# Kernel optimization log

Hardware: AMD Instinct MI355X
Metric: run time of the kernel (lower is better)

Reference implementation:

```python
import jax, jax.numpy as jnp
from jax import lax

D_MODEL = 2048
BATCH = 2
SEQ = 4096
DEPTH = 2
DEC_BATCH = 32
DEC_SEQ = 32
PAST_LEN = 2048

CHUNK = 64
N_MIXERS = 2
N_A_LAYERS = (DEPTH + 1) // 2
N_B_LAYERS = DEPTH // 2
HGRN_HEADS = 16
HGRN_DK = D_MODEL // HGRN_HEADS
HGRN_DV = D_MODEL // HGRN_HEADS
HGRN_QW = HGRN_HEADS * HGRN_DK
HGRN_VW = HGRN_HEADS * HGRN_DV
ATT_HEADS = 16
ATT_HEAD_DIM = D_MODEL // ATT_HEADS
N_PREV_CHUNKS = 8
BAND = N_PREV_CHUNKS * CHUNK
MAX_BACK = 2 * CHUNK
REL_ROWS = MAX_BACK + CHUNK
D_FF = 5632
CONV_W = 3
EPS = 1e-6


def rms_norm(x, g):
    xf = x.astype(jnp.float32)
    y = xf * lax.rsqrt(jnp.mean(xf * xf, axis=-1, keepdims=True) + EPS)
    return (y * g.astype(jnp.float32)).astype(x.dtype)


def gla_scan(q, k, v, log_f, S0):
    B, L, H, _ = q.shape
    blk = min(CHUNK, L)
    nb = L // blk

    def to_blocks(t):
        return t.astype(jnp.float32).reshape(B, nb, blk, H, t.shape[-1]).transpose(1, 0, 3, 2, 4)

    causal = jnp.tril(jnp.ones((blk, blk), dtype=bool))

    def step(S, inp):
        qc, kc, vc, gc = inp
        b = jnp.cumsum(gc, axis=2)
        diff = b[:, :, :, None, :] - b[:, :, None, :, :]
        decay = jnp.exp(jnp.where(causal[:, :, None], diff, -jnp.inf))
        scores = jnp.einsum('bhtsk,bhsk->bhts', qc[:, :, :, None, :] * decay, kc)
        o = (jnp.einsum('bhts,bhsv->bhtv', scores, vc)
             + jnp.einsum('bhtk,bhkv->bhtv', qc * jnp.exp(b), S))
        b_end = b[:, :, -1:, :]
        S = (jnp.exp(b_end[:, :, 0, :])[..., None] * S
             + jnp.einsum('bhsk,bhsv->bhkv', kc * jnp.exp(b_end - b), vc))
        return S, o

    S, o = lax.scan(step, S0.astype(jnp.float32), (to_blocks(q), to_blocks(k), to_blocks(v), to_blocks(log_f)))
    o = o.transpose(1, 0, 3, 2, 4).reshape(B, L, H, v.shape[-1])
    return o.astype(q.dtype), S.astype(S0.dtype)


def hgrn2_mixer(h, S0, w_in, lb, norm_o, w_o):
    B, L, _ = h.shape
    proj = h @ w_in
    q = proj[..., :HGRN_QW].reshape(B, L, HGRN_HEADS, HGRN_DK)
    fz = proj[..., HGRN_QW:2 * HGRN_QW].reshape(B, L, HGRN_HEADS, HGRN_DK).astype(jnp.float32)
    iv = proj[..., 2 * HGRN_QW:2 * HGRN_QW + HGRN_VW].reshape(B, L, HGRN_HEADS, HGRN_DV)
    g = proj[..., 2 * HGRN_QW + HGRN_VW:].reshape(B, L, HGRN_HEADS, HGRN_DV)
    lbh = lb.reshape(HGRN_HEADS, HGRN_DK)
    log_f = jnp.log(lbh + (1.0 - lbh) * jax.nn.sigmoid(fz))
    k = (1.0 - lbh) * jax.nn.sigmoid(-fz)
    o, S = gla_scan(q, k, iv, log_f, S0)
    o = rms_norm(o, norm_o) * jax.nn.silu(g)
    return o.reshape(B, L, HGRN_VW) @ w_o, S


def attn_project(h, w_qkv, q_norm, k_norm):
    B, L, _ = h.shape
    proj = h @ w_qkv
    q = proj[..., :D_MODEL].reshape(B, L, ATT_HEADS, ATT_HEAD_DIM)
    k = proj[..., D_MODEL:2 * D_MODEL].reshape(B, L, ATT_HEADS, ATT_HEAD_DIM)
    v = proj[..., 2 * D_MODEL:].reshape(B, L, ATT_HEADS, ATT_HEAD_DIM)
    return rms_norm(q, q_norm), rms_norm(k, k_norm), v


def band_attend(q, k, v, q_pos, k_pos, rel_bias):
    s = jnp.einsum('bnqhd,bnkhd->bnhqk', q, k).astype(jnp.float32) * (ATT_HEAD_DIM ** -0.5)
    rel = k_pos[:, None, :] - q_pos[:, :, None]
    idx = jnp.clip(rel, -MAX_BACK, CHUNK - 1) + MAX_BACK
    bias = jnp.transpose(rel_bias.astype(jnp.float32)[idx], (0, 3, 1, 2))
    q_chunk = (q_pos // CHUNK)[:, :, None]
    k_chunk = (k_pos // CHUNK)[:, None, :]
    valid = (k_pos[:, None, :] >= 0) & (k_chunk <= q_chunk) & (k_chunk >= q_chunk - N_PREV_CHUNKS)
    s = jnp.where(valid[None, :, None], s + bias[None], -jnp.inf)
    p = jax.nn.softmax(s, axis=-1).astype(v.dtype)
    return jnp.einsum('bnhqk,bnkhd->bnqhd', p, v)


def band_attn_prompt(h, w_qkv, q_norm, k_norm, rel_bias, w_o):
    B, L, _ = h.shape
    q, k, v = attn_project(h, w_qkv, q_norm, k_norm)
    nc = L // CHUNK
    pad = ((0, 0), (BAND, 0), (0, 0), (0, 0))
    idx = (jnp.arange(nc) * CHUNK)[:, None] + jnp.arange(BAND + CHUNK)[None, :]
    kb = jnp.pad(k, pad)[:, idx]
    vb = jnp.pad(v, pad)[:, idx]
    q_pos = jnp.arange(L).reshape(nc, CHUNK)
    o = band_attend(q.reshape(B, nc, CHUNK, ATT_HEADS, ATT_HEAD_DIM), kb, vb, q_pos, idx - BAND, rel_bias)
    keep = min(BAND, L)
    return o.reshape(B, L, D_MODEL) @ w_o, k[:, L - keep:], v[:, L - keep:]


def band_attn_sample(h, cache_k, cache_v, w_qkv, q_norm, k_norm, rel_bias, w_o):
    B, L, _ = h.shape
    q, k, v = attn_project(h, w_qkv, q_norm, k_norm)
    r = cache_k.shape[1]
    k_all = jnp.concatenate([cache_k.astype(k.dtype), k], axis=1)[:, None]
    v_all = jnp.concatenate([cache_v.astype(v.dtype), v], axis=1)[:, None]
    k_pos = jnp.arange(PAST_LEN - r, PAST_LEN + L)[None]
    q_pos = (PAST_LEN + jnp.arange(L))[None]
    o = band_attend(q[:, None], k_all, v_all, q_pos, k_pos, rel_bias)
    return o.reshape(B, L, D_MODEL) @ w_o, k, v


def conv_ffn(h, conv_state, w_in, conv_w, conv_b, w_down):
    L = h.shape[1]
    up = h @ w_in
    u = up[..., :D_FF]
    gate = up[..., D_FF:]
    u_ext = jnp.concatenate([conv_state.astype(u.dtype), u], axis=1)
    c = conv_b
    for j in range(CONV_W):
        c = c + u_ext[:, j:j + L] * conv_w[j]
    return (jax.nn.silu(c) * gate) @ w_down, u_ext[:, -(CONV_W - 1):]


def setup_inputs(seed: int = 0) -> dict:
    key = jax.random.key(seed)
    ks = jax.random.split(key, 24)

    def nrm(k, shape, scale):
        return jax.random.normal(k, shape, jnp.float32) * scale

    band_rows = min(BAND, PAST_LEN)
    return {
        "x_prompt": nrm(ks[0], (BATCH, SEQ, D_MODEL), 1.0),
        "x_sample": nrm(ks[1], (DEC_BATCH, DEC_SEQ, D_MODEL), 1.0),
        "state_a_S": nrm(ks[2], (N_A_LAYERS, DEC_BATCH, HGRN_HEADS, HGRN_DK, HGRN_DV), 0.5),
        "cache_b_k": nrm(ks[3], (N_B_LAYERS, DEC_BATCH, band_rows, ATT_HEADS, ATT_HEAD_DIM), 1.0),
        "cache_b_v": nrm(ks[4], (N_B_LAYERS, DEC_BATCH, band_rows, ATT_HEADS, ATT_HEAD_DIM), 1.0),
        "state_ffn_conv": nrm(ks[5], (DEPTH, DEC_BATCH, CONV_W - 1, D_FF), 1.0),
        "norm_mix": 1.0 + nrm(ks[6], (DEPTH, D_MODEL), 0.02),
        "norm_ffn": 1.0 + nrm(ks[7], (DEPTH, D_MODEL), 0.02),
        "a_w_in": nrm(ks[8], (N_A_LAYERS, D_MODEL, 2 * HGRN_QW + 2 * HGRN_VW), D_MODEL ** -0.5),
        "a_gamma_lb": nrm(ks[9], (DEPTH + 1, HGRN_QW), 1.0),
        "a_norm_o": 1.0 + nrm(ks[10], (N_A_LAYERS, HGRN_DV), 0.02),
        "a_w_o": nrm(ks[11], (N_A_LAYERS, HGRN_VW, D_MODEL), HGRN_VW ** -0.5),
        "b_w_qkv": nrm(ks[12], (N_B_LAYERS, D_MODEL, 3 * D_MODEL), D_MODEL ** -0.5),
        "b_q_norm": 1.0 + nrm(ks[13], (N_B_LAYERS, ATT_HEAD_DIM), 0.02),
        "b_k_norm": 1.0 + nrm(ks[14], (N_B_LAYERS, ATT_HEAD_DIM), 0.02),
        "b_rel_bias": nrm(ks[15], (N_B_LAYERS, REL_ROWS, ATT_HEADS), 0.1),
        "b_w_o": nrm(ks[16], (N_B_LAYERS, D_MODEL, D_MODEL), D_MODEL ** -0.5),
        "f_w_in": nrm(ks[17], (DEPTH, D_MODEL, 2 * D_FF), D_MODEL ** -0.5),
        "f_conv_w": nrm(ks[18], (DEPTH, CONV_W, D_FF), CONV_W ** -0.5),
        "f_conv_b": nrm(ks[19], (DEPTH, D_FF), 0.02),
        "f_w_down": nrm(ks[20], (DEPTH, D_FF, D_MODEL), D_FF ** -0.5),
    }


def reference(x_prompt, x_sample, state_a_S, cache_b_k, cache_b_v, state_ffn_conv,
              norm_mix, norm_ffn, a_w_in, a_gamma_lb, a_norm_o, a_w_o,
              b_w_qkv, b_q_norm, b_k_norm, b_rel_bias, b_w_o,
              f_w_in, f_conv_w, f_conv_b, f_w_down):
    lb_all = jnp.cumsum(jax.nn.softmax(a_gamma_lb.astype(jnp.float32), axis=0), axis=0)
    xp, xs = x_prompt, x_sample
    B = x_prompt.shape[0]
    a_Sp, a_Ss, b_kp, b_vp, b_ks, b_vs, f_cp, f_cs = [], [], [], [], [], [], [], []
    for i in range(DEPTH):
        j = i // N_MIXERS
        hp = rms_norm(xp, norm_mix[i])
        hs = rms_norm(xs, norm_mix[i])
        if i % N_MIXERS == 0:
            S_zero = jnp.zeros((B, HGRN_HEADS, HGRN_DK, HGRN_DV), jnp.float32)
            yp, Sp = hgrn2_mixer(hp, S_zero, a_w_in[j], lb_all[i], a_norm_o[j], a_w_o[j])
            ys, Ss = hgrn2_mixer(hs, state_a_S[j], a_w_in[j], lb_all[i], a_norm_o[j], a_w_o[j])
            a_Sp.append(Sp)
            a_Ss.append(Ss)
        else:
            yp, kp, vp = band_attn_prompt(hp, b_w_qkv[j], b_q_norm[j], b_k_norm[j], b_rel_bias[j], b_w_o[j])
            ys, ks_, vs_ = band_attn_sample(hs, cache_b_k[j], cache_b_v[j], b_w_qkv[j], b_q_norm[j],
                                            b_k_norm[j], b_rel_bias[j], b_w_o[j])
            b_kp.append(kp)
            b_vp.append(vp)
            b_ks.append(ks_)
            b_vs.append(vs_)
        xp = xp + yp
        xs = xs + ys
        conv_zero = jnp.zeros((B, CONV_W - 1, D_FF), xp.dtype)
        fp, cp = conv_ffn(rms_norm(xp, norm_ffn[i]), conv_zero, f_w_in[i], f_conv_w[i], f_conv_b[i], f_w_down[i])
        fs, cs = conv_ffn(rms_norm(xs, norm_ffn[i]), state_ffn_conv[i], f_w_in[i], f_conv_w[i], f_conv_b[i], f_w_down[i])
        xp = xp + fp
        xs = xs + fs
        f_cp.append(cp)
        f_cs.append(cs)
    return (xp, xs, jnp.stack(a_Sp), jnp.stack(a_Ss), jnp.stack(b_kp), jnp.stack(b_vp),
            jnp.stack(b_ks), jnp.stack(b_vs), jnp.stack(f_cp), jnp.stack(f_cs))
```

## Files before the change

kernel.hip:

```cpp
#include <hip/hip_runtime.h>
#include <hip/hip_cooperative_groups.h>
#include <cstdio>
#include <cstdint>
namespace cg = cooperative_groups;

#define DI __device__ __forceinline__
#define LAS __attribute__((address_space(3)))
#define GAS __attribute__((address_space(1)))
typedef unsigned short bf16;
typedef short bf16x8 __attribute__((ext_vector_type(8)));
typedef float f32x2 __attribute__((ext_vector_type(2)));
typedef float f32x4 __attribute__((ext_vector_type(4)));
typedef float f32x16 __attribute__((ext_vector_type(16)));
typedef unsigned u32x2 __attribute__((ext_vector_type(2)));
typedef unsigned u32x4 __attribute__((ext_vector_type(4)));
typedef __bf16 bf16x2_t __attribute__((ext_vector_type(2)));

#ifndef EN_MASK
#define EN_MASK 0xffffu
#endif
#ifndef REP_MASK
#define REP_MASK 0
#endif
#ifndef MK_N_LAUNCHES
#define MK_N_LAUNCHES 1
#endif

constexpr int D = 2048, TP = 8192, TS = 1024, T = TP + TS, SEQ = 4096, NH = 16, HD = 128, FF = 5632;
constexpr int NQKV = 3 * D, NWIN = 4 * D, NUP = 2 * FF;
constexpr int SROWS = 544;
constexpr float EPS = 1e-6f;
constexpr int NWAVES = 8, NTHR = 512;
constexpr int LDS_BYTES = 147456;

constexpr size_t MiB = 1u << 20;
constexpr size_t WS_WINA = 0, WS_WOA = 32 * MiB, WS_WQKV = 40 * MiB, WS_WOB = 64 * MiB, WS_FIN0 = 72 * MiB, WS_FIN1 = 116 * MiB, WS_FDN0 = 160 * MiB, WS_FDN1 = 182 * MiB;
constexpr size_t WS_LB = 204 * MiB, WS_HB = 205 * MiB, WS_QB = 241 * MiB, WS_MIX = 277 * MiB;
constexpr size_t WS_LOGF = WS_MIX, WS_VB = WS_MIX + 72 * MiB, WS_SG = WS_MIX + 108 * MiB, WS_OI = WS_MIX + 144 * MiB, WS_LOCAL = WS_MIX + 216 * MiB, WS_DEC = WS_MIX + 376 * MiB;
constexpr size_t WS_QKV = WS_MIX, WS_KN = WS_MIX + 108 * MiB, WS_KS = WS_MIX + 140 * MiB, WS_VT = WS_MIX + 208 * MiB, WS_VTS = WS_MIX + 240 * MiB;
constexpr size_t WS_UP = WS_MIX, WS_ACT = WS_MIX + 198 * MiB;
constexpr size_t WS_PART = WS_MIX + 300 * MiB;
constexpr size_t WS_BAR = WS_LB + 64 * 1024;
constexpr size_t WS_END = WS_MIX + 378 * MiB;

constexpr size_t O_YP = 0, O_YS = O_YP + (size_t)TP * D, O_SP = O_YS + (size_t)TS * D, O_SS = O_SP + 2 * 16 * 128 * 128, O_KP = O_SS + 32 * 16 * 128 * 128,
                 O_VP = O_KP + 2 * 512 * 2048, O_KSM = O_VP + 2 * 512 * 2048, O_VSM = O_KSM + 32 * 32 * 2048, O_CP = O_VSM + 32 * 32 * 2048, O_CS = O_CP + 2 * 2 * 2 * FF,
                 O_END = O_CS + 2 * 32 * 2 * FF;

struct Params {
    const float* x_prompt; const float* x_sample; const float* state_a_S; const float* cache_k; const float* cache_v; const float* conv_state;
    const float* norm_mix; const float* norm_ffn; const float* a_w_in; const float* a_gamma; const float* a_norm_o; const float* a_w_o;
    const float* b_w_qkv; const float* b_q_norm; const float* b_k_norm; const float* b_rel_bias; const float* b_w_o;
    const float* f_w_in; const float* f_conv_w; const float* f_conv_b; const float* f_w_down;
    float* out; unsigned char* ws; int ph_lo, ph_hi;
};

DI unsigned pk2(float lo, float hi) { f32x2 v = {lo, hi}; return __builtin_bit_cast(unsigned, __builtin_convertvector(v, bf16x2_t)); }
DI bf16 f2bf(float f) { return (bf16)(pk2(f, 0.f) & 0xffffu); }
DI float bflo(unsigned p) { return __uint_as_float(p << 16); }
DI float bfhi(unsigned p) { return __uint_as_float(p & 0xffff0000u); }
DI float wave_sum(float v) {
#pragma unroll
    for (int o = 1; o < 64; o <<= 1) v += __shfl_xor(v, o);
    return v;
}
DI float fexp(float x) { return __builtin_amdgcn_exp2f(x * 1.4426950408889634f); }
DI float fsigmoid(float z) { return __builtin_amdgcn_rcpf(1.f + fexp(-z)); }
DI float fsilu(float z) { return z * __builtin_amdgcn_rcpf(1.f + fexp(-z)); }
DI float flog(float x) { return __builtin_amdgcn_logf(x) * 0.6931471805599453f; }
DI int crow(int reg, int h) { return (reg & 3) + 8 * (reg >> 2) + 4 * h; }
#define MFMA32(a, b, c) __builtin_amdgcn_mfma_f32_32x32x16_bf16((a), (b), (c), 0, 0, 0)

namespace pg8 {
constexpr int BM = 256, BK = 64, HALF = 128, HTB = HALF * BK * 2, STAGE_BYTES = 8 * HTB, NXCD = 8, WGM = 8;
// ... 220 lines not shown
                    for (int n = 0; n < 2; ++n) acc[a][b][m][n] = (f32x4){0.f, 0.f, 0.f, 0.f};
        cur = nxt; cA = nA; cB = nB; ++ui;
    }
    PG8_WAIT_V(0);
    if (wr == 0) PG8_BAR;
    PG8_BAR;
#undef PG8_SA
#undef PG8_SB
#undef PG8_STAGE
#undef PG8_LDA
#undef PG8_LDB
#undef PG8_MMA
#undef PG8_WAIT_V
#undef PG8_WAIT_L
#undef PG8_BAR
#undef PG8_SCHED
}
}

struct Frame {
    Params p; LAS unsigned char* lds; int tid, lane, wave, G, bid;
    bf16 *WinA, *WoA, *Wqkv, *WoB, *Fin0, *Fin1, *Fdn0, *Fdn1;
    float* LB; bf16 *HB, *QB;
    float* LOGF; bf16 *VB, *SG; float *OI, *LOCAL, *DEC;
    bf16 *QKV, *KN, *KS, *VT, *VTS, *UP, *ACT;
};

DI void transpose_item(const float* __restrict__ W, int K, int N, bf16* __restrict__ WT, LAS float* scr, int item, int lane, const bool ilv = false) {
    const int nblk = N / 64, kb = item / nblk, nb = item % nblk, k0 = 64 * kb, n0 = 64 * nb;
    const int lr = lane >> 4, lc = (lane & 15) * 4;
    f32x4 v[16];
    const float* src = W + (size_t)(k0 + lr) * N + n0 + lc;
#pragma unroll
    for (int i = 0; i < 16; ++i) v[i] = *(const f32x4*)(src + (size_t)(4 * i) * N);
#pragma unroll
    for (int i = 0; i < 16; ++i) { LAS float* d = scr + (4 * i + lr) * 65 + lc; d[0] = v[i].x; d[1] = v[i].y; d[2] = v[i].z; d[3] = v[i].w; }
    asm volatile("s_waitcnt lgkmcnt(0)" ::: "memory");
    const int c = lane & 7;
#pragma unroll
    for (int j = 0; j < 8; ++j) { const int n = (lane >> 3) + 8 * j; const LAS float* s = scr + (8 * c) * 65 + n;
        u32x4 o; o.x = pk2(s[0 * 65], s[1 * 65]); o.y = pk2(s[2 * 65], s[3 * 65]); o.z = pk2(s[4 * 65], s[5 * 65]); o.w = pk2(s[6 * 65], s[7 * 65]);
        int nd = n0 + n; if (ilv) nd = (nd < FF) ? (((nd >> 7) << 8) + (nd & 127)) : ((((nd - FF) >> 7) << 8) + 128 + ((nd - FF) & 127));
        *(u32x4*)(WT + (size_t)nd * K + k0 + 8 * c) = o; }
    asm volatile("s_waitcnt lgkmcnt(0)" ::: "memory");
}
DI void rms_row(const float* __restrict__ xrow, const float* __restrict__ g, bf16* __restrict__ orow, int lane, const float* __restrict__ part, float* __restrict__ xdst) {
    const f32x4* xr = (const f32x4*)xrow + lane; const f32x4* gr = (const f32x4*)g + lane;
    f32x4 v[8]; float s = 0.f;
#pragma unroll
    for (int j = 0; j < 8; ++j) v[j] = xr[64 * j];
    if (part) {
#pragma unroll
        for (int sl = 0; sl < 8; ++sl) { const f32x4* pr = (const f32x4*)(part + (size_t)sl * TS * D) + lane;
#pragma unroll
            for (int j = 0; j < 8; ++j) v[j] += pr[64 * j]; }
#pragma unroll
        for (int j = 0; j < 8; ++j) ((f32x4*)xdst + lane)[64 * j] = v[j];
    }
#pragma unroll
    for (int j = 0; j < 8; ++j) s += (v[j].x * v[j].x + v[j].y * v[j].y) + (v[j].z * v[j].z + v[j].w * v[j].w);
    const float rstd = rsqrtf(wave_sum(s) * (1.f / D) + EPS);
    u32x2* o8 = (u32x2*)orow + lane;
#pragma unroll
    for (int j = 0; j < 8; ++j) { const f32x4 gg = gr[64 * j]; u32x2 o; o.x = pk2(v[j].x * rstd * gg.x, v[j].y * rstd * gg.y); o.y = pk2(v[j].z * rstd * gg.z, v[j].w * rstd * gg.w); o8[64 * j] = o; }
}
DI void rms_phase(Frame& F, const float* srcP, const float* srcS, const float* g, const float* part, float* xs) {
    const int gw = F.bid * NWAVES + F.wave, NGW = F.G * NWAVES;
    for (int m = gw; m < T; m += NGW) {
        if (m < TP) rms_row(srcP + (size_t)m * D, g, F.HB + (size_t)m * D, F.lane, nullptr, nullptr);
        else rms_row(srcS + (size_t)(m - TP) * D, g, F.HB + (size_t)m * D, F.lane, part ? part + (size_t)(m - TP) * D : nullptr, xs + (size_t)(m - TP) * D);
    }
}
DI void fin_phase(Frame& F, float* xs, const float* part) {
    const int gt = F.bid * NTHR + F.tid, NGT = F.G * NTHR;
    for (int it = gt; it < TS * D / 4; it += NGT) {
        f32x4 v = ((const f32x4*)xs)[it];
#pragma unroll
        for (int sl = 0; sl < 8; ++sl) v += ((const f32x4*)(part + (size_t)sl * TS * D))[it];
        ((f32x4*)xs)[it] = v;
    }
}
DI void p0_phase(Frame& F) {
    const Params& p = F.p;
    LAS float* scr = (LAS float*)(F.lds + F.wave * 16640);
    const int gw = F.bid * NWAVES + F.wave, NGW = F.G * NWAVES;
    constexpr int I_WINA = (D / 64) * (NWIN / 64), I_WO = (D / 64) * (D / 64), I_QKV = (D / 64) * (NQKV / 64), I_FIN = (D / 64) * (NUP / 64), I_FDN = (FF / 64) * (D / 64);
    constexpr int NITEMS = I_WINA + 2 * I_WO + I_QKV + 2 * I_FIN + 2 * I_FDN;
    for (int it = gw; it < NITEMS; it += NGW) {
        int r = it;
        if (r < I_WINA) { transpose_item(p.a_w_in, D, NWIN, F.WinA, scr, r, F.lane); continue; } r -= I_WINA;
        if (r < I_WO) { transpose_item(p.a_w_o, D, D, F.WoA, scr, r, F.lane); continue; } r -= I_WO;
        if (r < I_QKV) { transpose_item(p.b_w_qkv, D, NQKV, F.Wqkv, scr, r, F.lane); continue; } r -= I_QKV;
        if (r < I_WO) { transpose_item(p.b_w_o, D, D, F.WoB, scr, r, F.lane); continue; } r -= I_WO;
        if (r < I_FIN) { transpose_item(p.f_w_in, D, NUP, F.Fin0, scr, r, F.lane, true); continue; } r -= I_FIN;
        if (r < I_FIN) { transpose_item(p.f_w_in + (size_t)D * NUP, D, NUP, F.Fin1, scr, r, F.lane, true); continue; } r -= I_FIN;
        if (r < I_FDN) { transpose_item(p.f_w_down, FF, D, F.Fdn0, scr, r, F.lane); continue; } r -= I_FDN;
        transpose_item(p.f_w_down + (size_t)FF * D, FF, D, F.Fdn1, scr, r, F.lane);
    }
    for (int c = F.bid * NTHR + F.tid; c < D; c += F.G * NTHR) {
        const float g0 = p.a_gamma[c], g1 = p.a_gamma[D + c], g2 = p.a_gamma[2 * D + c];
        const float mx = fmaxf(g0, fmaxf(g1, g2));
        const float e0 = __expf(g0 - mx), e1 = __expf(g1 - mx), e2 = __expf(g2 - mx);
        F.LB[c] = e0 / (e0 + e1 + e2);
    }
    rms_phase(F, p.x_prompt, p.x_sample, p.norm_mix, nullptr, nullptr);
}

constexpr int GLA_UNITS = 2048 + 512;
constexpr int QT_STRIDE = 136, TT_STRIDE = 72;
constexpr int L_BCUM = 0, L_QT = 32768, L_KT = L_QT + 64 * QT_STRIDE * 2, L_KHT = L_KT + 64 * QT_STRIDE * 2, L_VT = L_KHT + 128 * TT_STRIDE * 2, L_PM = L_VT + 128 * TT_STRIDE * 2, L_GLA_END = L_PM + 64 * TT_STRIDE * 2;
static_assert(L_GLA_END <= LDS_BYTES, "gla lds");

DI f32x16 mma_lds(const LAS bf16* A, int astride, int arow0, const LAS bf16* B, int bstride, int brow0, int nks, int lane) {
    f32x16 acc; for (int i = 0; i < 16; ++i) acc[i] = 0.f;
    const int r = lane & 31, hf = lane >> 5;
    const LAS bf16* ap = A + (arow0 + r) * astride + 8 * hf; const LAS bf16* bp = B + (brow0 + r) * bstride + 8 * hf;
    for (int ks = 0; ks < nks; ++ks) { const bf16x8 a = *(const LAS bf16x8*)(ap + 16 * ks), b = *(const LAS bf16x8*)(bp + 16 * ks); acc = MFMA32(a, b, acc); }
    return acc;
}

template <int BLK>
DI void gla_a_unit(Frame& F, int u, int row0, int h) {
    LAS float* bcum = (LAS float*)(F.lds + L_BCUM);
    LAS bf16* qt = (LAS bf16*)(F.lds + L_QT); LAS bf16* kt = (LAS bf16*)(F.lds + L_KT); LAS bf16* khT = (LAS bf16*)(F.lds + L_KHT);
    LAS bf16* vT = (LAS bf16*)(F.lds + L_VT); LAS bf16* Pm = (LAS bf16*)(F.lds + L_PM);
    const int tid = F.tid, lane = F.lane, w = F.wave;
    const size_t hoff = (size_t)h * HD;
    constexpr int SEG = BLK / 4;
    { const int seg = tid >> 7, kc = tid & 127; float a = 0.f;
      const float* lp = F.LOGF + (size_t)(row0 + seg * SEG) * D + hoff + kc;
#pragma unroll
// ... 170 lines not shown
    constexpr int NCG = FF / 8, NHB = T / 32;
    const float* cw = p.f_conv_w + (size_t)layer * 3 * FF; const float* cbp = p.f_conv_b + (size_t)layer * FF;
    const float* eu_first = edge; const float* eg_first = edge + (size_t)NHB * 2 * FF; const float* eu_last = edge + (size_t)NHB * 4 * FF;
    for (int it = gt; it < NHB * NCG; it += NGT) {
        const int hb = it / NCG, c0 = (it % NCG) * 8;
        const bool smp = hb >= 256; const bool first = smp || ((hb & 127) == 0), lastb = smp || ((hb & 127) == 127);
        float um2[8], um1[8], u0[8], u1[8], g0[8], g1[8], w0[8], w1[8], w2[8], bb[8];
#pragma unroll
        for (int e = 0; e < 8; ++e) { w0[e] = cw[c0 + e]; w1[e] = cw[FF + c0 + e]; w2[e] = cw[2 * FF + c0 + e]; bb[e] = cbp[c0 + e]; um2[e] = 0.f; um1[e] = 0.f;
            u0[e] = eu_first[((size_t)hb * 2) * FF + c0 + e]; u1[e] = eu_first[((size_t)hb * 2 + 1) * FF + c0 + e];
            g0[e] = eg_first[((size_t)hb * 2) * FF + c0 + e]; g1[e] = eg_first[((size_t)hb * 2 + 1) * FF + c0 + e]; }
        if (first) {
            if (smp) { const float* st = p.conv_state + ((size_t)(layer * 32 + (hb - 256)) * 2) * FF + c0;
#pragma unroll
                for (int e = 0; e < 8; ++e) { um2[e] = st[e]; um1[e] = st[FF + e]; } }
        } else {
#pragma unroll
            for (int e = 0; e < 8; ++e) { um2[e] = eu_last[((size_t)(hb - 1) * 2) * FF + c0 + e]; um1[e] = eu_last[((size_t)(hb - 1) * 2 + 1) * FF + c0 + e]; }
        }
        float a0[8], a1[8];
#pragma unroll
        for (int e = 0; e < 8; ++e) { a0[e] = fsilu(bb[e] + um2[e] * w0[e] + um1[e] * w1[e] + u0[e] * w2[e]) * g0[e]; a1[e] = fsilu(bb[e] + um1[e] * w0[e] + u0[e] * w1[e] + u1[e] * w2[e]) * g1[e]; }
        u32x4 o; o.x = pk2(a0[0], a0[1]); o.y = pk2(a0[2], a0[3]); o.z = pk2(a0[4], a0[5]); o.w = pk2(a0[6], a0[7]);
        *(u32x4*)(F.ACT + (size_t)(hb * 32) * FF + c0) = o;
        o.x = pk2(a1[0], a1[1]); o.y = pk2(a1[2], a1[3]); o.z = pk2(a1[4], a1[5]); o.w = pk2(a1[6], a1[7]);
        *(u32x4*)(F.ACT + (size_t)(hb * 32 + 1) * FF + c0) = o;
        if (lastb) {
            float* dst = smp ? p.out + O_CS + ((size_t)(layer * 32 + (hb - 256)) * 2) * FF + c0 : p.out + O_CP + ((size_t)(layer * 2 + (hb >> 7)) * 2) * FF + c0;
#pragma unroll
            for (int e = 0; e < 8; ++e) { dst[e] = eu_last[((size_t)hb * 2) * FF + c0 + e]; dst[FF + e] = eu_last[((size_t)hb * 2 + 1) * FF + c0 + e]; }
        }
    }
}
DI void prep_phase(Frame& F) {
    const Params& p = F.p;
    const int gw = F.bid * NWAVES + F.wave, NGW = F.G * NWAVES, lane = F.lane;
    const float qscale = 0.08838834764831845f * 1.4426950408889634f;
    for (int m = gw; m < T; m += NGW) {
        const bf16* src = F.QKV + (size_t)m * NQKV + lane * 8;
        const bool smp = m >= TP; const int b = smp ? (m - TP) >> 5 : m >> 12, t = smp ? (m - TP) & 31 : m & 4095;
        const int hc = (lane & 15) * 8;
        u32x4 xq[4], xk[4], xv[4];
#pragma unroll
        for (int j = 0; j < 4; ++j) { xq[j] = *(const u32x4*)(src + j * 512); xk[j] = *(const u32x4*)(src + D + j * 512); xv[j] = *(const u32x4*)(src + 2 * D + j * 512); }
        float* ko = nullptr; float* vo = nullptr;
        if (smp) { ko = p.out + O_KSM + (size_t)(m - TP) * D + lane * 8; vo = p.out + O_VSM + (size_t)(m - TP) * D + lane * 8; }
        else if (t >= SEQ - 512) { ko = p.out + O_KP + ((size_t)b * 512 + (t - (SEQ - 512))) * D + lane * 8; vo = p.out + O_VP + ((size_t)b * 512 + (t - (SEQ - 512))) * D + lane * 8; }
        const f32x4 gq0 = *(const f32x4*)(p.b_q_norm + hc), gq1 = *(const f32x4*)(p.b_q_norm + hc + 4);
        const f32x4 gk0 = *(const f32x4*)(p.b_k_norm + hc), gk1 = *(const f32x4*)(p.b_k_norm + hc + 4);
        bf16* qdst = F.QB + (size_t)m * D + lane * 8;
        bf16* kdst = smp ? F.KS + ((size_t)b * SROWS + 512 + t) * D + lane * 8 : F.KN + (size_t)m * D + lane * 8;
#pragma unroll
        for (int j = 0; j < 4; ++j) {
            { const u32x4 x = xq[j]; const float v[8] = {bflo(x.x), bfhi(x.x), bflo(x.y), bfhi(x.y), bflo(x.z), bfhi(x.z), bflo(x.w), bfhi(x.w)};
              float ss = 0.f;
#pragma unroll
              for (int e = 0; e < 8; ++e) ss += v[e] * v[e];
              ss += __shfl_xor(ss, 1); ss += __shfl_xor(ss, 2); ss += __shfl_xor(ss, 4); ss += __shfl_xor(ss, 8);
              const float rstd = rsqrtf(ss * (1.f / HD) + EPS) * qscale;
              u32x4 o; o.x = pk2(v[0] * rstd * gq0.x, v[1] * rstd * gq0.y); o.y = pk2(v[2] * rstd * gq0.z, v[3] * rstd * gq0.w);
              o.z = pk2(v[4] * rstd * gq1.x, v[5] * rstd * gq1.y); o.w = pk2(v[6] * rstd * gq1.z, v[7] * rstd * gq1.w);
              *(u32x4*)(qdst + j * 512) = o; }
            { const u32x4 x = xk[j]; const float v[8] = {bflo(x.x), bfhi(x.x), bflo(x.y), bfhi(x.y), bflo(x.z), bfhi(x.z), bflo(x.w), bfhi(x.w)};
              float ss = 0.f;
#pragma unroll
              for (int e = 0; e < 8; ++e) ss += v[e] * v[e];
              ss += __shfl_xor(ss, 1); ss += __shfl_xor(ss, 2); ss += __shfl_xor(ss, 4); ss += __shfl_xor(ss, 8);
              const float rstd = rsqrtf(ss * (1.f / HD) + EPS);
              const f32x4 a = {v[0] * rstd * gk0.x, v[1] * rstd * gk0.y, v[2] * rstd * gk0.z, v[3] * rstd * gk0.w};
              const f32x4 c = {v[4] * rstd * gk1.x, v[5] * rstd * gk1.y, v[6] * rstd * gk1.z, v[7] * rstd * gk1.w};
              u32x4 o; o.x = pk2(a.x, a.y); o.y = pk2(a.z, a.w); o.z = pk2(c.x, c.y); o.w = pk2(c.z, c.w);
              *(u32x4*)(kdst + j * 512) = o;
              if (ko) { *(f32x4*)(ko + j * 512) = a; *(f32x4*)(ko + j * 512 + 4) = c; } }
            if (vo) { const u32x4 x = xv[j];
              const f32x4 a = {bflo(x.x), bfhi(x.x), bflo(x.y), bfhi(x.y)}, c = {bflo(x.z), bfhi(x.z), bflo(x.w), bfhi(x.w)};
              *(f32x4*)(vo + j * 512) = a; *(f32x4*)(vo + j * 512 + 4) = c; }
        }
    }
    { const int gt = F.bid * NTHR + F.tid, NGT = F.G * NTHR;
      for (int it0 = gt; it0 < 32 * 512 * (D / 8); it0 += 4 * NGT) {
          f32x4 a[4], c[4];
#pragma unroll
          for (int j = 0; j < 4; ++j) { const int it = it0 + j * NGT; if (it < 32 * 512 * (D / 8)) { const int row = it >> 8, cc = (it & 255) * 8;
              a[j] = *(const f32x4*)(p.cache_k + (size_t)row * D + cc); c[j] = *(const f32x4*)(p.cache_k + (size_t)row * D + cc + 4); } }
#pragma unroll
          for (int j = 0; j < 4; ++j) { const int it = it0 + j * NGT; if (it < 32 * 512 * (D / 8)) { const int row = it >> 8, cc = (it & 255) * 8, b = row >> 9, jj = row & 511;
              u32x4 o; o.x = pk2(a[j].x, a[j].y); o.y = pk2(a[j].z, a[j].w); o.z = pk2(c[j].x, c[j].y); o.w = pk2(c[j].z, c[j].w);
              *(u32x4*)(F.KS + ((size_t)b * SROWS + jj) * D + cc) = o; } }
      } }
    { LAS bf16* tile = (LAS bf16*)(F.lds + F.wave * 16640);
      constexpr int NP = 2 * 64 * 16, NS = 32 * 16 * 9;
      for (int it = gw; it < NP + NS; it += NGW) {
          int nrows = 64; bf16* dst; int dstride;
          if (it < NP) {
              const int h = it & 15, tb = (it >> 4) & 63, b = it >> 10;
              const bf16* src = F.QKV + (size_t)(b * SEQ + tb * 64) * NQKV + 2 * D + h * HD + 2 * lane;
              unsigned u[64];
#pragma unroll
              for (int i = 0; i < 64; ++i) u[i] = *(const unsigned*)(src + (size_t)i * NQKV);
#pragma unroll
              for (int i = 0; i < 64; ++i) *(LAS unsigned*)(tile + i * 130 + 2 * lane) = u[i];
              dst = F.VT + ((size_t)(b * 16 + h) * HD) * SEQ + tb * 64; dstride = SEQ;
          } else {
              const int r = it - NP, h = r & 15, jb = (r >> 4) % 9, b = r / 144;
              if (jb < 8) {
                  const float* src = p.cache_v + ((size_t)(b * 512 + jb * 64) * NH + h) * HD + 2 * lane;
#pragma unroll
                  for (int hh = 0; hh < 2; ++hh) {
                      f32x2 x[32];
#pragma unroll
                      for (int i = 0; i < 32; ++i) x[i] = *(const f32x2*)(src + (size_t)(32 * hh + i) * D);
#pragma unroll
                      for (int i = 0; i < 32; ++i) *(LAS unsigned*)(tile + (32 * hh + i) * 130 + 2 * lane) = pk2(x[i].x, x[i].y);
                  }
              } else {
                  nrows = 32;
                  const bf16* src = F.QKV + (size_t)(TP + b * 32) * NQKV + 2 * D + h * HD + 2 * lane;
                  unsigned u[32];
#pragma unroll
                  for (int i = 0; i < 32; ++i) u[i] = *(const unsigned*)(src + (size_t)i * NQKV);
#pragma unroll
                  for (int i = 0; i < 32; ++i) *(LAS unsigned*)(tile + i * 130 + 2 * lane) = u[i];
              }
              dst = F.VTS + ((size_t)(b * 16 + h) * HD) * SROWS + jb * 64; dstride = SROWS;
          }
          asm volatile("s_waitcnt lgkmcnt(0)" ::: "memory");
          const int tp = lane & 31, dh = lane >> 5;
          if (2 * tp < nrows) {
#pragma unroll 8
              for (int pp = 0; pp < 64; ++pp) { const int dv = 2 * pp + dh;
                  const unsigned lo = tile[(2 * tp) * 130 + dv], hi = tile[(2 * tp + 1) * 130 + dv];
                  *(unsigned*)(dst + (size_t)dv * dstride + 2 * tp) = lo | (hi << 16); }
          }
          asm volatile("s_waitcnt lgkmcnt(0)" ::: "memory");
      } }
}
DI void attn_step(f32x16 (&oacc)[4], float& mrun, float& lsum, const bf16x8 (&qf)[8], const bf16x8 (&kf)[8], const bf16x8 (&vf)[2][4], int relb, const LAS float* bias, float bias0, int hf) {
    f32x16 s; for (int i = 0; i < 16; ++i) s[i] = 0.f;
#pragma unroll
    for (int kk = 0; kk < 8; ++kk) s = MFMA32(kf[kk], qf[kk], s);
    if (relb + 31 <= -128) {
#pragma unroll
        for (int i = 0; i < 16; ++i) s[i] += bias0;
    } else {
#pragma unroll
        for (int i = 0; i < 16; ++i) { int rel = relb + crow(i, hf); rel = rel < -128 ? -128 : (rel > 63 ? 63 : rel); s[i] += bias[rel + 128]; }
    }
    float mt = s[0];
#pragma unroll
    for (int i = 1; i < 16; ++i) mt = fmaxf(mt, s[i]);
    mt = fmaxf(mt, __shfl_xor(mt, 32));
    const float mnew = fmaxf(mrun, mt), alpha = __builtin_amdgcn_exp2f(mrun - mnew);
    mrun = mnew;
    float ps = 0.f; float pv[16];
#pragma unroll
    for (int i = 0; i < 16; ++i) { pv[i] = __builtin_amdgcn_exp2f(s[i] - mnew); ps += pv[i]; }
    lsum = lsum * alpha + ps;
#pragma unroll
    for (int bl = 0; bl < 4; ++bl)
#pragma unroll
        for (int i = 0; i < 16; ++i) oacc[bl][i] *= alpha;
#pragma unroll
    for (int kb = 0; kb < 2; ++kb) {
        u32x4 pb; pb.x = pk2(pv[8 * kb], pv[8 * kb + 1]); pb.y = pk2(pv[8 * kb + 2], pv[8 * kb + 3]); pb.z = pk2(pv[8 * kb + 4], pv[8 * kb + 5]); pb.w = pk2(pv[8 * kb + 6], pv[8 * kb + 7]);
        const bf16x8 pfr = __builtin_bit_cast(bf16x8, pb);
#pragma unroll
        for (int bl = 0; bl < 4; ++bl) oacc[bl] = MFMA32(vf[kb][bl], pfr, oacc[bl]);
    }
// ... 201 lines not shown
        F.tid = tid_; F.lane = F.tid & 63; F.wave = __builtin_amdgcn_readfirstlane(F.tid >> 6); F.G = gridDim.x; F.bid = blockIdx.x;
        F.WinA = (bf16*)(ws + WS_WINA); F.WoA = (bf16*)(ws + WS_WOA); F.Wqkv = (bf16*)(ws + WS_WQKV); F.WoB = (bf16*)(ws + WS_WOB);
        F.Fin0 = (bf16*)(ws + WS_FIN0); F.Fin1 = (bf16*)(ws + WS_FIN1); F.Fdn0 = (bf16*)(ws + WS_FDN0); F.Fdn1 = (bf16*)(ws + WS_FDN1);
        F.LB = (float*)(ws + WS_LB); F.HB = (bf16*)(ws + WS_HB); F.QB = (bf16*)(ws + WS_QB);
        F.LOGF = (float*)(ws + WS_LOGF); F.VB = (bf16*)(ws + WS_VB); F.SG = (bf16*)(ws + WS_SG); F.OI = (float*)(ws + WS_OI); F.LOCAL = (float*)(ws + WS_LOCAL); F.DEC = (float*)(ws + WS_DEC);
        F.QKV = (bf16*)(ws + WS_QKV); F.KN = (bf16*)(ws + WS_KN); F.KS = (bf16*)(ws + WS_KS); F.VT = (bf16*)(ws + WS_VT); F.VTS = (bf16*)(ws + WS_VTS);
        F.UP = (bf16*)(ws + WS_UP); F.ACT = (bf16*)(ws + WS_ACT);
        switch (ph) {
        case PH_P0: if (EN_MASK & 1) p0_phase(F); break;
        case PH_GLA_A: if (EN_MASK & 2) gla_a_phase(F); break;
        case PH_SCAN: if (EN_MASK & 4) scan_phase(F); break;
        case PH_GLA_C: if (EN_MASK & 8) gla_c_phase(F); break;
        case PH_RMS_F0: if (EN_MASK & 16) rms_phase(F, X, prm.x_sample, prm.norm_ffn, (const float*)(ws + WS_PART), X + (size_t)TP * D); break;
        case PH_RMS_M1: if (EN_MASK & 16) rms_phase(F, X, X + (size_t)TP * D, prm.norm_mix + D, (const float*)(ws + WS_PART), X + (size_t)TP * D); break;
        case PH_RMS_F1: if (EN_MASK & 16) rms_phase(F, X, X + (size_t)TP * D, prm.norm_ffn + D, (const float*)(ws + WS_PART), X + (size_t)TP * D); break;
        case PH_FIN: fin_phase(F, X + (size_t)TP * D, (const float*)(ws + WS_PART)); break;
        case PH_CONV0: if (EN_MASK & 32) convfix_phase(F, 0, (const float*)(ws + WS_PART)); break;
        case PH_CONV1: if (EN_MASK & 32) convfix_phase(F, 1, (const float*)(ws + WS_PART)); break;
        case PH_PREP: if (EN_MASK & 64) prep_phase(F); break;
        case PH_ATTN: if (EN_MASK & 128) attn_phase(F); break;
        default: if (EN_MASK & 256) {
            pg8::Gemm g; pg8::Epi E; E.mode = 2; E.cw = nullptr; E.cbias = nullptr; E.ldo = D; E.ob = nullptr; E.of = X; E.resP = X; E.resS = X + (size_t)TP * D;
            E.lb = F.LB; E.logf = F.LOGF; E.wsb = ws;
            g.A = F.HB; g.M = T; g.K = D; g.N = D; g.Bt = F.WoA;
            if (ph == PH_G1) { g.Bt = F.WinA; g.N = NWIN; E.mode = 0; }
            else if (ph == PH_G2) { g.Bt = F.WoA; E.resP = prm.x_prompt; E.resS = prm.x_sample; }
            else if (ph == PH_G3_0 || ph == PH_G3_1) { const int l = (ph == PH_G3_1); g.Bt = l ? F.Fin1 : F.Fin0; g.N = NUP; E.mode = 3; E.cw = prm.f_conv_w + (size_t)l * 3 * FF; E.cbias = prm.f_conv_b + (size_t)l * FF; }
            else if (ph == PH_G4_0 || ph == PH_G4_1) { g.A = F.ACT; g.Bt = (ph == PH_G4_1) ? F.Fdn1 : F.Fdn0; g.K = FF; }
            else if (ph == PH_G5) { g.Bt = F.Wqkv; g.N = NQKV; E.mode = 1; E.ob = F.QKV; E.ldo = NQKV; }
            else { g.Bt = F.WoB; }
            E.part = (float*)(ws + WS_PART); E.act = F.ACT; E.edge = (float*)(ws + WS_PART);
            pg8::StaticOrder S; S.init(g.M, g.N, g.K, F.G, F.bid, E.mode == 2);
            pg8::gemm_phase(F.lds, g, S, E, F.tid);
        } break;
        }
      }
        if (prm.ph_hi > 1000) grid.sync();
        if (ph + 1 < prm.ph_hi) xcd_barrier(xbar);
    }
}

extern "C" void kernel_launch(void* const* d_in, const int* in_sizes, int n_in, void* d_out, int out_size, void* d_ws, size_t ws_size, hipStream_t stream) {
    static int grid_blocks = 0;
    if (!grid_blocks) {
        int dev = 0, cus = 0, per_cu = 0;
        hipGetDevice(&dev);
        hipDeviceGetAttribute(&cus, hipDeviceAttributeMultiprocessorCount, dev);
        if (hipFuncSetAttribute((const void*)fwd_megakernel, hipFuncAttributeMaxDynamicSharedMemorySize, LDS_BYTES) != hipSuccess) fprintf(stderr, "kernel_launch: hipFuncSetAttribute failed\n");
        hipOccupancyMaxActiveBlocksPerMultiprocessor(&per_cu, (const void*)fwd_megakernel, NTHR, LDS_BYTES);
        if (per_cu < 1) per_cu = 1;
        if (per_cu > 1) per_cu = 1;
        grid_blocks = cus * per_cu;
        if (n_in != 21 || (size_t)out_size != O_END || ws_size < WS_END) fprintf(stderr, "kernel_launch: unexpected sizes n_in %d out %d ws %zu (need %zu)\n", n_in, out_size, ws_size, (size_t)WS_END);
    }
    Params p{};
    p.x_prompt = (const float*)d_in[0]; p.x_sample = (const float*)d_in[1]; p.state_a_S = (const float*)d_in[2]; p.cache_k = (const float*)d_in[3]; p.cache_v = (const float*)d_in[4];
    p.conv_state = (const float*)d_in[5]; p.norm_mix = (const float*)d_in[6]; p.norm_ffn = (const float*)d_in[7]; p.a_w_in = (const float*)d_in[8]; p.a_gamma = (const float*)d_in[9];
    p.a_norm_o = (const float*)d_in[10]; p.a_w_o = (const float*)d_in[11]; p.b_w_qkv = (const float*)d_in[12]; p.b_q_norm = (const float*)d_in[13]; p.b_k_norm = (const float*)d_in[14];
    p.b_rel_bias = (const float*)d_in[15]; p.b_w_o = (const float*)d_in[16]; p.f_w_in = (const float*)d_in[17]; p.f_conv_w = (const float*)d_in[18]; p.f_conv_b = (const float*)d_in[19];
    p.f_w_down = (const float*)d_in[20];
    p.out = (float*)d_out; p.ws = (unsigned char*)d_ws;
#if MK_N_LAUNCHES == 1
    p.ph_lo = 0; p.ph_hi = NPH;
    if (hipMemsetAsync((char*)d_ws + WS_BAR, 0, 16384, stream) != hipSuccess) fprintf(stderr, "kernel_launch: memset of barrier words failed\n");
    void* args[] = {&p};
    hipError_t e = hipLaunchCooperativeKernel((const void*)fwd_megakernel, dim3(grid_blocks), dim3(NTHR), args, LDS_BYTES, stream);
// ... 9 lines not shown
```

Before: 2.669 ms.

## Overlap weight conversion and cache prep with GEMM tail blocks

Splits the one-time weight transpose/convert so the layer-1 FFN weights are converted by blocks left idle in the tail of the first GEMM phase. The cache-K bf16 fill and the cache-V transpose likewise move out of the prep phase into the idle tail blocks of the FFN-up and QKV GEMM phases. The workspace layout is reshuffled so these early-written buffers do not alias the regions in use at those points. Non-temporal loads and stores are added for the streaming conversions. The aim is to fill load-imbalance gaps in the GEMMs, at the risk of competing for bandwidth with the GEMM blocks still running and of workspace aliasing mistakes.

```diff
diff --git a/kernel.hip b/kernel.hip
--- a/kernel.hip
+++ b/kernel.hip
@@ -37,9 +37,9 @@
 constexpr size_t WS_WINA = 0, WS_WOA = 32 * MiB, WS_WQKV = 40 * MiB, WS_WOB = 64 * MiB, WS_FIN0 = 72 * MiB, WS_FIN1 = 116 * MiB, WS_FDN0 = 160 * MiB, WS_FDN1 = 182 * MiB;
 constexpr size_t WS_LB = 204 * MiB, WS_HB = 205 * MiB, WS_QB = 241 * MiB, WS_MIX = 277 * MiB;
 constexpr size_t WS_LOGF = WS_MIX, WS_VB = WS_MIX + 72 * MiB, WS_SG = WS_MIX + 108 * MiB, WS_OI = WS_MIX + 144 * MiB, WS_LOCAL = WS_MIX + 216 * MiB, WS_DEC = WS_MIX + 376 * MiB;
-constexpr size_t WS_QKV = WS_MIX, WS_KN = WS_MIX + 108 * MiB, WS_KS = WS_MIX + 140 * MiB, WS_VT = WS_MIX + 208 * MiB, WS_VTS = WS_MIX + 240 * MiB;
-constexpr size_t WS_UP = WS_MIX, WS_ACT = WS_MIX + 198 * MiB;
-constexpr size_t WS_PART = WS_MIX + 300 * MiB;
+constexpr size_t WS_KS = WS_MIX, WS_VTS = WS_MIX + 68 * MiB, WS_QKV = WS_MIX + 136 * MiB, WS_KN = WS_MIX + 244 * MiB, WS_VT = WS_MIX + 276 * MiB;
+constexpr size_t WS_UP = WS_MIX + 136 * MiB, WS_ACT = WS_MIX + 136 * MiB;
+constexpr size_t WS_PART = WS_MIX + 236 * MiB;
 constexpr size_t WS_BAR = WS_LB + 64 * 1024;
 constexpr size_t WS_END = WS_MIX + 378 * MiB;
 
@@ -326,7 +326,7 @@
     f32x4 v[16];
     const float* src = W + (size_t)(k0 + lr) * N + n0 + lc;
 #pragma unroll
-    for (int i = 0; i < 16; ++i) v[i] = *(const f32x4*)(src + (size_t)(4 * i) * N);
+    for (int i = 0; i < 16; ++i) v[i] = __builtin_nontemporal_load((const f32x4*)(src + (size_t)(4 * i) * N));
 #pragma unroll
     for (int i = 0; i < 16; ++i) { LAS float* d = scr + (4 * i + lr) * 65 + lc; d[0] = v[i].x; d[1] = v[i].y; d[2] = v[i].z; d[3] = v[i].w; }
     asm volatile("s_waitcnt lgkmcnt(0)" ::: "memory");
@@ -335,7 +335,7 @@
     for (int j = 0; j < 8; ++j) { const int n = (lane >> 3) + 8 * j; const LAS float* s = scr + (8 * c) * 65 + n;
         u32x4 o; o.x = pk2(s[0 * 65], s[1 * 65]); o.y = pk2(s[2 * 65], s[3 * 65]); o.z = pk2(s[4 * 65], s[5 * 65]); o.w = pk2(s[6 * 65], s[7 * 65]);
         int nd = n0 + n; if (ilv) nd = (nd < FF) ? (((nd >> 7) << 8) + (nd & 127)) : ((((nd - FF) >> 7) << 8) + 128 + ((nd - FF) & 127));
-        *(u32x4*)(WT + (size_t)nd * K + k0 + 8 * c) = o; }
+        __builtin_nontemporal_store(o, (u32x4*)(WT + (size_t)nd * K + k0 + 8 * c)); }
     asm volatile("s_waitcnt lgkmcnt(0)" ::: "memory");
 }
 DI void rms_row(const float* __restrict__ xrow, const float* __restrict__ g, bf16* __restrict__ orow, int lane, const float* __restrict__ part, float* __restrict__ xdst) {
@@ -374,23 +374,26 @@
         ((f32x4*)xs)[it] = v;
     }
 }
-DI void p0_phase(Frame& F) {
+constexpr int I_WINA = (D / 64) * (NWIN / 64), I_WO = (D / 64) * (D / 64), I_QKV = (D / 64) * (NQKV / 64), I_FIN = (D / 64) * (NUP / 64), I_FDN = (FF / 64) * (D / 64);
+constexpr int WC_EARLY = I_WINA + 2 * I_WO + I_QKV + I_FIN + I_FDN, WC_ALL = WC_EARLY + I_FIN + I_FDN;
+DI void wconv_items(Frame& F, int it_lo, int it_hi, int widx, int nw) {
     const Params& p = F.p;
     LAS float* scr = (LAS float*)(F.lds + F.wave * 16640);
-    const int gw = F.bid * NWAVES + F.wave, NGW = F.G * NWAVES;
-    constexpr int I_WINA = (D / 64) * (NWIN / 64), I_WO = (D / 64) * (D / 64), I_QKV = (D / 64) * (NQKV / 64), I_FIN = (D / 64) * (NUP / 64), I_FDN = (FF / 64) * (D / 64);
-    constexpr int NITEMS = I_WINA + 2 * I_WO + I_QKV + 2 * I_FIN + 2 * I_FDN;
-    for (int it = gw; it < NITEMS; it += NGW) {
+    for (int it = it_lo + widx * NWAVES + F.wave; it < it_hi; it += nw * NWAVES) {
         int r = it;
         if (r < I_WINA) { transpose_item(p.a_w_in, D, NWIN, F.WinA, scr, r, F.lane); continue; } r -= I_WINA;
         if (r < I_WO) { transpose_item(p.a_w_o, D, D, F.WoA, scr, r, F.lane); continue; } r -= I_WO;
         if (r < I_QKV) { transpose_item(p.b_w_qkv, D, NQKV, F.Wqkv, scr, r, F.lane); continue; } r -= I_QKV;
         if (r < I_WO) { transpose_item(p.b_w_o, D, D, F.WoB, scr, r, F.lane); continue; } r -= I_WO;
         if (r < I_FIN) { transpose_item(p.f_w_in, D, NUP, F.Fin0, scr, r, F.lane, true); continue; } r -= I_FIN;
+        if (r < I_FDN) { transpose_item(p.f_w_down, FF, D, F.Fdn0, scr, r, F.lane); continue; } r -= I_FDN;
         if (r < I_FIN) { transpose_item(p.f_w_in + (size_t)D * NUP, D, NUP, F.Fin1, scr, r, F.lane, true); continue; } r -= I_FIN;
-        if (r < I_FDN) { transpose_item(p.f_w_down, FF, D, F.Fdn0, scr, r, F.lane); continue; } r -= I_FDN;
         transpose_item(p.f_w_down + (size_t)FF * D, FF, D, F.Fdn1, scr, r, F.lane);
     }
+}
+DI void p0_phase(Frame& F) {
+    const Params& p = F.p;
+    wconv_items(F, 0, WC_EARLY, F.bid, F.G);
     for (int c = F.bid * NTHR + F.tid; c < D; c += F.G * NTHR) {
         const float g0 = p.a_gamma[c], g1 = p.a_gamma[D + c], g2 = p.a_gamma[2 * D + c];
         const float mx = fmaxf(g0, fmaxf(g1, g2));
@@ -627,6 +630,69 @@
         }
     }
 }
+DI void cacheK_fill(Frame& F, int widx, int nw) {
+    const Params& p = F.p;
+    const int gt = widx * NTHR + F.tid, NGT = nw * NTHR;
+    for (int it0 = gt; it0 < 32 * 512 * (D / 8); it0 += 4 * NGT) {
+        f32x4 a[4], c[4];
+#pragma unroll
+        for (int j = 0; j < 4; ++j) { const int it = it0 + j * NGT; if (it < 32 * 512 * (D / 8)) { const int row = it >> 8, cc = (it & 255) * 8;
+            a[j] = __builtin_nontemporal_load((const f32x4*)(p.cache_k + (size_t)row * D + cc)); c[j] = __builtin_nontemporal_load((const f32x4*)(p.cache_k + (size_t)row * D + cc + 4)); } }
+#pragma unroll
+        for (int j = 0; j < 4; ++j) { const int it = it0 + j * NGT; if (it < 32 * 512 * (D / 8)) { const int row = it >> 8, cc = (it & 255) * 8, b = row >> 9, jj = row & 511;
+            u32x4 o; o.x = pk2(a[j].x, a[j].y); o.y = pk2(a[j].z, a[j].w); o.z = pk2(c[j].x, c[j].y); o.w = pk2(c[j].z, c[j].w);
+            __builtin_nontemporal_store(o, (u32x4*)(F.KS + ((size_t)b * SROWS + jj) * D + cc)); } }
+    }
+}
+constexpr int VT_NP = 2 * 64 * 16, VT_NN = 32 * 16, VT_NC = 32 * 16 * 8;
+DI void vtrans_items(Frame& F, int it_lo, int it_hi, int widx, int nw) {
+    const Params& p = F.p; const int lane = F.lane;
+    LAS bf16* tile = (LAS bf16*)(F.lds + F.wave * 16640);
+    for (int it = it_lo + widx * NWAVES + F.wave; it < it_hi; it += nw * NWAVES) {
+        int nrows = 64; bf16* dst; int dstride;
+        if (it < VT_NP) {
+            const int h = it & 15, tb = (it >> 4) & 63, b = it >> 10;
+            const bf16* src = F.QKV + (size_t)(b * SEQ + tb * 64) * NQKV + 2 * D + h * HD + 2 * lane;
+            unsigned u[64];
+#pragma unroll
+            for (int i = 0; i < 64; ++i) u[i] = *(const unsigned*)(src + (size_t)i * NQKV);
+#pragma unroll
+            for (int i = 0; i < 64; ++i) *(LAS unsigned*)(tile + i * 130 + 2 * lane) = u[i];
+            dst = F.VT + ((size_t)(b * 16 + h) * HD) * SEQ + tb * 64; dstride = SEQ;
+        } else if (it < VT_NP + VT_NN) {
+            const int r = it - VT_NP, h = r & 15, b = r >> 4;
+            nrows = 32;
+            const bf16* src = F.QKV + (size_t)(TP + b * 32) * NQKV + 2 * D + h * HD + 2 * lane;
+            unsigned u[32];
+#pragma unroll
+            for (int i = 0; i < 32; ++i) u[i] = *(const unsigned*)(src + (size_t)i * NQKV);
+#pragma unroll
+            for (int i = 0; i < 32; ++i) *(LAS unsigned*)(tile + i * 130 + 2 * lane) = u[i];
+            dst = F.VTS + ((size_t)(b * 16 + h) * HD) * SROWS + 512; dstride = SROWS;
+        } else {
+            const int r = it - VT_NP - VT_NN, h = r & 15, jb = (r >> 4) & 7, b = r >> 7;
+            const float* src = p.cache_v + ((size_t)(b * 512 + jb * 64) * NH + h) * HD + 2 * lane;
+#pragma unroll
+            for (int hh = 0; hh < 2; ++hh) {
+                f32x2 x[32];
+#pragma unroll
+                for (int i = 0; i < 32; ++i) x[i] = __builtin_nontemporal_load((const f32x2*)(src + (size_t)(32 * hh + i) * D));
+#pragma unroll
+                for (int i = 0; i < 32; ++i) *(LAS unsigned*)(tile + (32 * hh + i) * 130 + 2 * lane) = pk2(x[i].x, x[i].y);
+            }
+            dst = F.VTS + ((size_t)(b * 16 + h) * HD) * SROWS + jb * 64; dstride = SROWS;
+        }
+        asm volatile("s_waitcnt lgkmcnt(0)" ::: "memory");
+        const int tp = lane & 31, dh = lane >> 5;
+        if (2 * tp < nrows) {
+#pragma unroll 8
+            for (int pp = 0; pp < 64; ++pp) { const int dv = 2 * pp + dh;
+                const unsigned lo = tile[(2 * tp) * 130 + dv], hi = tile[(2 * tp + 1) * 130 + dv];
+                *(unsigned*)(dst + (size_t)dv * dstride + 2 * tp) = lo | (hi << 16); }
+        }
+        asm volatile("s_waitcnt lgkmcnt(0)" ::: "memory");
+    }
+}
 DI void prep_phase(Frame& F) {
     const Params& p = F.p;
     const int gw = F.bid * NWAVES + F.wave, NGW = F.G * NWAVES, lane = F.lane;
@@ -672,63 +738,7 @@
               *(f32x4*)(vo + j * 512) = a; *(f32x4*)(vo + j * 512 + 4) = c; }
         }
     }
-    { const int gt = F.bid * NTHR + F.tid, NGT = F.G * NTHR;
-      for (int it0 = gt; it0 < 32 * 512 * (D / 8); it0 += 4 * NGT) {
-          f32x4 a[4], c[4];
-#pragma unroll
-          for (int j = 0; j < 4; ++j) { const int it = it0 + j * NGT; if (it < 32 * 512 * (D / 8)) { const int row = it >> 8, cc = (it & 255) * 8;
-              a[j] = *(const f32x4*)(p.cache_k + (size_t)row * D + cc); c[j] = *(const f32x4*)(p.cache_k + (size_t)row * D + cc + 4); } }
-#pragma unroll
-          for (int j = 0; j < 4; ++j) { const int it = it0 + j * NGT; if (it < 32 * 512 * (D / 8)) { const int row = it >> 8, cc = (it & 255) * 8, b = row >> 9, jj = row & 511;
-              u32x4 o; o.x = pk2(a[j].x, a[j].y); o.y = pk2(a[j].z, a[j].w); o.z = pk2(c[j].x, c[j].y); o.w = pk2(c[j].z, c[j].w);
-              *(u32x4*)(F.KS + ((size_t)b * SROWS + jj) * D + cc) = o; } }
-      } }
-    { LAS bf16* tile = (LAS bf16*)(F.lds + F.wave * 16640);
-      constexpr int NP = 2 * 64 * 16, NS = 32 * 16 * 9;
-      for (int it = gw; it < NP + NS; it += NGW) {
-          int nrows = 64; bf16* dst; int dstride;
-          if (it < NP) {
-              const int h = it & 15, tb = (it >> 4) & 63, b = it >> 10;
-              const bf16* src = F.QKV + (size_t)(b * SEQ + tb * 64) * NQKV + 2 * D + h * HD + 2 * lane;
-              unsigned u[64];
-#pragma unroll
-              for (int i = 0; i < 64; ++i) u[i] = *(const unsigned*)(src + (size_t)i * NQKV);
-#pragma unroll
-              for (int i = 0; i < 64; ++i) *(LAS unsigned*)(tile + i * 130 + 2 * lane) = u[i];
-              dst = F.VT + ((size_t)(b * 16 + h) * HD) * SEQ + tb * 64; dstride = SEQ;
-          } else {
-              const int r = it - NP, h = r & 15, jb = (r >> 4) % 9, b = r / 144;
-              if (jb < 8) {
-                  const float* src = p.cache_v + ((size_t)(b * 512 + jb * 64) * NH + h) * HD + 2 * lane;
-#pragma unroll
-                  for (int hh = 0; hh < 2; ++hh) {
-                      f32x2 x[32];
-#pragma unroll
-                      for (int i = 0; i < 32; ++i) x[i] = *(const f32x2*)(src + (size_t)(32 * hh + i) * D);
-#pragma unroll
-                      for (int i = 0; i < 32; ++i) *(LAS unsigned*)(tile + (32 * hh + i) * 130 + 2 * lane) = pk2(x[i].x, x[i].y);
-                  }
-              } else {
-                  nrows = 32;
-                  const bf16* src = F.QKV + (size_t)(TP + b * 32) * NQKV + 2 * D + h * HD + 2 * lane;
-                  unsigned u[32];
-#pragma unroll
-                  for (int i = 0; i < 32; ++i) u[i] = *(const unsigned*)(src + (size_t)i * NQKV);
-#pragma unroll
-                  for (int i = 0; i < 32; ++i) *(LAS unsigned*)(tile + i * 130 + 2 * lane) = u[i];
-              }
-              dst = F.VTS + ((size_t)(b * 16 + h) * HD) * SROWS + jb * 64; dstride = SROWS;
-          }
-          asm volatile("s_waitcnt lgkmcnt(0)" ::: "memory");
-          const int tp = lane & 31, dh = lane >> 5;
-          if (2 * tp < nrows) {
-#pragma unroll 8
-              for (int pp = 0; pp < 64; ++pp) { const int dv = 2 * pp + dh;
-                  const unsigned lo = tile[(2 * tp) * 130 + dv], hi = tile[(2 * tp + 1) * 130 + dv];
-                  *(unsigned*)(dst + (size_t)dv * dstride + 2 * tp) = lo | (hi << 16); }
-          }
-          asm volatile("s_waitcnt lgkmcnt(0)" ::: "memory");
-      } }
+    vtrans_items(F, 0, VT_NP + VT_NN, F.bid, F.G);
 }
 DI void attn_step(f32x16 (&oacc)[4], float& mrun, float& lsum, const bf16x8 (&qf)[8], const bf16x8 (&kf)[8], const bf16x8 (&vf)[2][4], int relb, const LAS float* bias, float bias0, int hf) {
     f32x16 s; for (int i = 0; i < 16; ++i) s[i] = 0.f;
@@ -996,6 +1006,15 @@
             E.part = (float*)(ws + WS_PART); E.act = F.ACT; E.edge = (float*)(ws + WS_PART);
             pg8::StaticOrder S; S.init(g.M, g.N, g.K, F.G, F.bid, E.mode == 2);
             pg8::gemm_phase(F.lds, g, S, E, F.tid);
+            if (ph == PH_G1 || ph == PH_G3_0 || ph == PH_G5) {
+                const int rem = S.nitems % F.G;
+                if (rem == 0 || F.bid >= rem) {
+                    const int widx = rem ? F.bid - rem : F.bid, nw = rem ? F.G - rem : F.G;
+                    if (ph == PH_G1) wconv_items(F, WC_EARLY, WC_ALL, widx, nw);
+                    else if (ph == PH_G3_0) cacheK_fill(F, widx, nw);
+                    else vtrans_items(F, VT_NP + VT_NN, VT_NP + VT_NN + VT_NC, widx, nw);
+                }
+            }
         } break;
         }
       }
```

New measurement: 2.608 ms. 1.02x faster.
